# Kernel tuning notes

Measured on AMD Instinct MI355X. Metric: run time of the kernel, lower is better.

Reference implementation:

```python
import jax, jax.numpy as jnp
from jax import lax
import numpy as np

D_MODEL = 1024
BATCH = 16
SEQ = 256
DEPTH = 2
DEC_BATCH = 2
DEC_SEQ = 2048

GRID_W = 64
EXPAND = 2
D_INNER = EXPAND * D_MODEL
D_A = D_INNER // 2
DK_A = 128
H_A = D_A // DK_A
DV_A = D_A // H_A
D_B = D_INNER // 2
HS_B = 64
H_B = D_B // HS_B
R_DECAY = 64
R_ICL = 64
D_C = D_INNER
H_C = 4
DH_C = D_C // H_C
CHUNK_A = 32
CHUNK_C = 64
N_EVEN = (DEPTH + 1) // 2
N_ODD = DEPTH // 2
SHIFT_W_B = 3 * D_B + 2 * R_DECAY + 2 * R_ICL
IN_EVEN = 5 * D_A + SHIFT_W_B + D_B
IN_ODD = 5 * D_C + 4 * H_C
EPS = 1e-6
GN_EPS_B = 64e-5
F32 = jnp.float32


def _split(x, sizes):
    return jnp.split(x, np.cumsum(sizes)[:-1].tolist(), axis=-1)


def _rms_norm(x, g):
    xf = x.astype(F32)
    y = xf * lax.rsqrt(jnp.mean(xf * xf, axis=-1, keepdims=True) + EPS)
    return (y * g.astype(F32)).astype(x.dtype)


def _head_rms(y, g):
    b, t = y.shape[:2]
    y = y * lax.rsqrt(jnp.mean(y * y, axis=-1, keepdims=True) + EPS)
    return y.reshape(b, t, -1) * g.astype(F32)


def _head_group_norm(y, g, bias):
    b, t = y.shape[:2]
    yc = y - jnp.mean(y, axis=-1, keepdims=True)
    yn = yc * lax.rsqrt(jnp.mean(yc * yc, axis=-1, keepdims=True) + GN_EPS_B)
    return yn.reshape(b, t, -1) * g.astype(F32) + bias.astype(F32)


def _ada(cond, w, b):
    m = jax.nn.silu(cond) @ w + b
    shift, scale, gate = jnp.split(m, 3, axis=-1)
    return shift[:, None], scale[:, None], gate[:, None]


def _centred_shift(p, mu):
    prev = jnp.pad(p[:, :-1], ((0, 0), (1, 0), (0, 0)))
    nxt = jnp.pad(p[:, 1:], ((0, 0), (0, 1), (0, 0)))
    return p + mu[0] * (prev - p) + mu[1] * (nxt - p)


def _flip(a):
    return jnp.flip(a, axis=1)


def _to_chunks(a, L):
    b, t = a.shape[:2]
    a = a.reshape((b, t // L, L) + a.shape[2:])
    return jnp.moveaxis(jnp.moveaxis(a, 1, 0), 2, 3)


def _from_chunks(a):
    a = jnp.moveaxis(jnp.moveaxis(a, 3, 2), 0, 1)
    return a.reshape((a.shape[0], a.shape[1] * a.shape[2]) + a.shape[3:])


def _hgrn2_chunked(q, k, v, log_f, s0):
    L = CHUNK_A
    causal = jnp.tril(jnp.ones((L, L), dtype=bool))[:, :, None]

    def step(S, blk):
        qc, kc, vc, gc = blk
        b = jnp.cumsum(gc, axis=2)
        o = jnp.einsum("bhtd,bhde->bhte", qc * jnp.exp(b), S)
        rel = jnp.where(causal, b[:, :, :, None, :] - b[:, :, None, :, :], -jnp.inf)
        att = jnp.einsum("bhtd,bhsd,bhtsd->bhts", qc, kc, jnp.exp(rel))
        o = o + jnp.einsum("bhts,bhse->bhte", att, vc)
        b_end = b[:, :, -1:, :]
        S = jnp.exp(b_end[:, :, 0, :, None]) * S + jnp.einsum("bhsd,bhse->bhde", kc * jnp.exp(b_end - b), vc)
        return S, o

    S, o = lax.scan(step, s0, tuple(_to_chunks(a, L) for a in (q, k, v, log_f)))
    return _from_chunks(o), S


def _rwkv7_scan(r, log_w, k, v, kk, a, s0):
    def step(S, inp):
        rt, lwt, kt, vt, kkt, at = inp
        sa = jnp.einsum("bhvk,bhk->bhv", S, kkt)
        S = (S * jnp.exp(lwt)[:, :, None, :] - sa[..., None] * (kkt * at)[:, :, None, :]
             + vt[..., None] * kt[:, :, None, :])
        return S, jnp.einsum("bhvk,bhk->bhv", S, rt)

    S, y = lax.scan(step, s0, tuple(jnp.moveaxis(t, 1, 0) for t in (r, log_w, k, v, kk, a)))
    return jnp.moveaxis(y, 0, 1), S


def _mlstm_chunked(q, k, v, log_i, log_f, C0, n0, m0):
    L = CHUNK_C
    causal = jnp.tril(jnp.ones((L, L), dtype=bool))

    def step(carry, blk):
        C, n, m = carry
        qc, kc, vc, ic, fc = blk
        b = jnp.cumsum(fc, axis=-1)
        log_d = jnp.where(causal, b[..., :, None] - b[..., None, :] + ic[..., None, :], -jnp.inf)
        log_prev = b + m[..., None]
        m_t = jnp.maximum(log_prev, jnp.max(log_d, axis=-1))
        w_prev = jnp.exp(log_prev - m_t)
        s = jnp.einsum("bhtd,bhsd->bhts", qc, kc) * jnp.exp(log_d - m_t[..., None])
        num = w_prev[..., None] * jnp.einsum("bhtd,bhde->bhte", qc, C) + jnp.einsum("bhts,bhse->bhte", s, vc)
        den = w_prev * jnp.einsum("bhtd,bhd->bht", qc, n) + jnp.sum(s, axis=-1)
        h = num / jnp.maximum(jnp.abs(den), jnp.exp(-m_t))[..., None]
        log_s = b[..., -1:] - b + ic
        m_new = jnp.maximum(b[..., -1] + m, jnp.max(log_s, axis=-1))
        w_s = jnp.exp(log_s - m_new[..., None])
        w_old = jnp.exp(b[..., -1] + m - m_new)
        C = w_old[..., None, None] * C + jnp.einsum("bhs,bhsd,bhse->bhde", w_s, kc, vc)
        n = w_old[..., None] * n + jnp.einsum("bhs,bhsd->bhd", w_s, kc)
        return (C, n, m_new), h

    (C, n, m), h = lax.scan(step, (C0, n0, m0), tuple(_to_chunks(a, L) for a in (q, k, v, log_i, log_f)))
    return _from_chunks(h), C, n, m


def _short_conv(x, w, b, rows):
    bsz, t, ch = x.shape
    w = w.astype(x.dtype)
    if rows is None:
        y = lax.conv_general_dilated(x, w[1][:, None, :], (1,), "SAME",
                                     dimension_numbers=("NWC", "WIO", "NWC"), feature_group_count=ch)
    else:
        y = lax.conv_general_dilated(x.reshape(bsz, rows, GRID_W, ch), w[:, :, None, :], (1, 1), "SAME",
                                     dimension_numbers=("NHWC", "HWIO", "NHWC"),
                                     feature_group_count=ch).reshape(bsz, t, ch)
    return y + b.astype(x.dtype)


def _hgrn_rwkv_mixer(h, w_in, w_out, lb, hg_g, mu, w0, w2, a0, a2, k_k, k_a, r_k, gn_g, gn_b, s_hgrn, s_rwkv):
    bsz, t, _ = h.shape
    q_a, i_a, ff_a, fb_a, z_a, sh_in, z_b = _split(h @ w_in, [D_A] * 5 + [SHIFT_W_B, D_B])
    heads = lambda a, nh: a.astype(F32).reshape(bsz, t, nh, -1)
    lb = lb.astype(F32)
    q = heads(q_a, H_A)
    v_a = heads(i_a, H_A)

    def hgrn_gate(f_pre):
        f = lb + (1.0 - lb) * jax.nn.sigmoid(f_pre.astype(F32))
        return heads(jnp.log(f), H_A), heads(1.0 - f, H_A)

    lf_f, k_f = hgrn_gate(ff_a)
    lf_b, k_b = hgrn_gate(fb_a)
    s_hgrn = s_hgrn.astype(F32)
    o_f, sa_f = _hgrn2_chunked(q, k_f, v_a, lf_f, s_hgrn[:, 0])
    o_b, sa_b = _hgrn2_chunked(_flip(q), _flip(k_b), _flip(v_a), _flip(lf_b), s_hgrn[:, 1])
    out_a = _head_rms(o_f + _flip(o_b), hg_g) * jax.nn.silu(z_a.astype(F32))
    sh = _centred_shift(sh_in.astype(F32), mu.astype(F32))
    r, k, v, wl_f, wl_b, al_f, al_b = _split(sh, [D_B] * 3 + [R_DECAY] * 2 + [R_ICL] * 2)
    kk = heads(k * k_k, H_B)
    kk = kk / jnp.maximum(jnp.sqrt(jnp.sum(kk * kk, axis=-1, keepdims=True)), 1e-12)
    r_h = heads(r, H_B)
    v_h = heads(v, H_B)
    s_rwkv = s_rwkv.astype(F32)

    def rwkv_dir(wl, al, d, rev):
        u = w0[d] + jnp.tanh(wl) @ w2[d]
        log_w = heads(-jnp.exp(-jax.nn.softplus(-u) - 0.5), H_B)
        a = jax.nn.sigmoid(a0[d] + al @ a2[d])
        kd = k * (1.0 + (a - 1.0) * k_a)
        a, kd = heads(a, H_B), heads(kd, H_B)
        bonus = jnp.sum(r_h * kd * r_k, axis=-1, keepdims=True) * v_h
        seq = (r_h, log_w, kd, v_h, kk, a)
        if rev:
            seq = tuple(_flip(x) for x in seq)
        y, s = _rwkv7_scan(*seq, s_rwkv[:, d])
        return (_flip(y) if rev else y), bonus, s

    y_f, bo_f, sr_f = rwkv_dir(wl_f, al_f, 0, False)
    y_b, bo_b, sr_b = rwkv_dir(wl_b, al_b, 1, True)
    out_b = (_head_group_norm(y_f + y_b, gn_g, gn_b) + (bo_f + bo_b).reshape(bsz, t, -1)) * jax.nn.silu(z_b.astype(F32))
    out = jnp.concatenate([out_a, out_b], axis=-1).astype(h.dtype) @ w_out
    return out, jnp.stack([sa_f, sa_b], axis=1), jnp.stack([sr_f, sr_b], axis=1)


def _mlstm_mixer(h, w_in, w_out, conv_w, conv_b, gate_b, norm_g, s_c, s_n, s_m, rows):
    bsz, t, _ = h.shape
    qk, v, o, z, gates = _split(h @ w_in, [2 * D_C, D_C, D_C, D_C, 4 * H_C])
    qk = jax.nn.silu(_short_conv(qk, conv_w, conv_b, rows)).astype(F32)
    heads = lambda a: a.astype(F32).reshape(bsz, t, H_C, DH_C)
    q = heads(qk[..., :D_C])
    k = heads(qk[..., D_C:]) * (DH_C ** -0.5)
    v = heads(v)
    g = gates.astype(F32).reshape(bsz, t, 4, H_C) + gate_b.astype(F32)
    s_c, s_n, s_m = s_c.astype(F32), s_n.astype(F32), s_m.astype(F32)

    def run(d, rev):
        seq = (q, k, v, g[:, :, d], jax.nn.log_sigmoid(g[:, :, 2 + d]))
        if rev:
            seq = tuple(_flip(a) for a in seq)
        hd, C, n, m = _mlstm_chunked(*seq, s_c[:, d], s_n[:, d], s_m[:, d])
        return (_flip(hd) if rev else hd), C, n, m

    h_f, c_f, n_f, m_f = run(0, False)
    h_b, c_b, n_b, m_b = run(1, True)
    y = jax.nn.sigmoid(heads(o)) * (h_f + h_b)
    y = _head_rms(y, norm_g) * jax.nn.silu(z.astype(F32))
    return (y.astype(h.dtype) @ w_out, jnp.stack([c_f, c_b], axis=1),
            jnp.stack([n_f, n_b], axis=1), jnp.stack([m_f, m_b], axis=1))


def setup_inputs(seed: int = 0) -> dict:
    key = jax.random.key(seed)
    ks = iter(jax.random.split(key, 48))
    nrm = lambda shape, s: jax.random.normal(next(ks), shape, F32) * s
    inp = {}
    inp["x_prompt"] = nrm((BATCH, SEQ, D_MODEL), 1.0)
    inp["x_sample"] = nrm((DEC_BATCH, DEC_SEQ, D_MODEL), 1.0)
    inp["c"] = nrm((DEC_BATCH, D_MODEL), 1.0)
    inp["state_hgrn"] = nrm((DEC_BATCH, N_EVEN, 2, H_A, DK_A, DV_A), 0.3)
    inp["state_rwkv"] = nrm((DEC_BATCH, N_EVEN, 2, H_B, HS_B, HS_B), 0.1)
    inp["state_mlstm_C"] = nrm((DEC_BATCH, N_ODD, 2, H_C, DH_C, DH_C), 0.05)
    inp["state_mlstm_n"] = nrm((DEC_BATCH, N_ODD, 2, H_C, DH_C), 0.1)
# ... rest of the reference not shown
```

## Files before the change

### kernel.hip

```cpp
#include <hip/hip_runtime.h>
#include <cstdio>
#include <cstdint>

#define LAS __attribute__((address_space(3)))
#define GAS __attribute__((address_space(1)))
typedef unsigned short bf16_t;
typedef short bf16x8 __attribute__((ext_vector_type(8)));
typedef float f32x4 __attribute__((ext_vector_type(4)));
typedef float f32x2 __attribute__((ext_vector_type(2)));
typedef unsigned u32x4 __attribute__((ext_vector_type(4)));
typedef unsigned u32x2 __attribute__((ext_vector_type(2)));

namespace pg8 {
#define PG8_LAS __attribute__((address_space(3)))
constexpr int BM = 256, BK = 64, HALF = 128, HTB = HALF * BK * 2, STAGE_BYTES = 8 * HTB, NXCD = 8, WGM = 8;

__host__ __device__ __forceinline__ int lds_byte(int r, int c) { const int st = (r >> 4) * 2 + (c >> 5), rr = r & 15, cc = c & 31, ob = rr * 64 + cc * 2; return st * 1024 + (ob ^ (((ob >> 9) & 1) << 5)); }
__host__ __device__ __forceinline__ void stage_rc(int b, int& R, int& C) { const int st = b / 1024, sb = b % 1024, swz = sb ^ (((sb >> 9) & 1) << 5); R = (st >> 1) * 16 + swz / 64; C = (st & 1) * 32 + (swz % 64) / 2; }
__host__ __device__ __forceinline__ int perm32(int rho) { const int n = rho >> 4, i = rho & 15; return 8 * (i >> 2) + 4 * n + (i & 3); }

struct Unit { int pm, pn, ks; };
struct Gemm { const bf16_t* A; const bf16_t* Bt; int M, N, K, ld; };

struct StaticOrder {
// ... 532 lines not shown
__device__ __forceinline__ void hgrn_pre_load(const Args& a, int tid, int gtb, int h, int dir, unsigned (&pq)[8], unsigned (&pf)[8]) {
    const bf16_t* P = (const bf16_t*)(a.ws + WS_PROJ);
    const int m0 = gtb * 32, ch = tid & 127, tq = tid >> 7; const int fcol = (dir ? 3072 : 2048) + h * 128 + ch;
#pragma unroll
    for (int i = 0; i < 8; ++i) { const int ii = 8 * tq + i; const int t = dir ? 31 - ii : ii; const bf16_t* row = P + (size_t)(m0 + t) * IN_EVEN; pq[i] = row[h * 128 + ch]; pf[i] = row[fcol]; }
}
__device__ __forceinline__ void hgrn_pre_job(const Args& a, LAS unsigned char* lds, int tid, int gtb, int h, int dir, const unsigned (&pq)[8], const unsigned (&pf)[8]) {
    bf16_t* QA = (bf16_t*)(a.ws + (dir ? WS_HQA1 : WS_HQA0)); bf16_t* KT = (bf16_t*)(a.ws + (dir ? WS_HKT1 : WS_HKT0));
    float* SC = (float*)(a.ws + WS_HSC) + (size_t)(dir * 256 + gtb) * 3072;
    const int m0 = gtb * 32, ch = tid & 127, tq = tid >> 7;
    LAS unsigned char* Qi = lds + HP_QA; LAS unsigned char* Ki = lds + HP_KT; LAS float* tot = (LAS float*)(lds + HP_TOT);
    const float l0 = a.in[15][h * 128 + ch], l1 = a.in[15][1024 + h * 128 + ch];
    const float lb = 1.f / (1.f + __expf(l1 - l0));
    float bl[8], kv[8]; float run = 0.f;
#pragma unroll
    for (int i = 0; i < 8; ++i) { const float f = lb + (1.f - lb) * sigm(bflo(pf[i])); run += __logf(f); bl[i] = run; kv[i] = 1.f - f; }
    tot[tq * 128 + ch] = run;
    __syncthreads();
    { const float t0 = tot[ch], t1 = tot[128 + ch], t2 = tot[256 + ch], t3 = tot[384 + ch];
      const float off = tq == 0 ? 0.f : (tq == 1 ? t0 : (tq == 2 ? t0 + t1 : t0 + t1 + t2));
      const float bmid = t0 + t1, bend = (t0 + t1) + (t2 + t3);
#pragma unroll
      for (int i = 0; i < 8; ++i) { const float b = off + bl[i]; const int s = 8 * tq + i;
          const float ek = __expf(bmid - b), ea = __builtin_amdgcn_rcpf(ek);
          *(LAS unsigned short*)(Qi + s * 272 + ch * 2) = (unsigned short)f2bf(bflo(pq[i]) * ea);
          *(LAS unsigned short*)(Ki + s * 272 + ch * 2) = (unsigned short)f2bf(kv[i] * ek); }
      if (tq == 0) { SC[h * 128 + ch] = __expf(bmid); SC[1024 + h * 128 + ch] = __expf(bend); SC[2048 + h * 128 + ch] = __expf(bend - bmid); } }
    __syncthreads();
    { const int s = tid >> 4, dc = tid & 15; const size_t o = (size_t)(m0 + s) * 1024 + h * 128 + dc * 8;
      *(u32x4*)(QA + o) = *(const LAS u32x4*)(Qi + s * 272 + dc * 16); *(u32x4*)(KT + o) = *(const LAS u32x4*)(Ki + s * 272 + dc * 16); }
    __syncthreads();
}
__device__ __forceinline__ void hgrn_pre_bundle(const Args& a, LAS unsigned char* lds, int tid, int job0) {
    unsigned qA[8], fA[8], qB[8], fB[8];
#define HP_DEC(j) ((j) >> 4), (((j) >> 1) & 7), ((j) & 1)
    hgrn_pre_load(a, tid, HP_DEC(job0), qA, fA);
#pragma unroll 1
    for (int i = 0; i < 16; i += 2) {
        hgrn_pre_load(a, tid, HP_DEC(job0 + i + 1), qB, fB);
        hgrn_pre_job(a, lds, tid, HP_DEC(job0 + i), qA, fA);
        if (i + 2 < 16) hgrn_pre_load(a, tid, HP_DEC(job0 + i + 2), qA, fA);
        hgrn_pre_job(a, lds, tid, HP_DEC(job0 + i + 1), qB, fB);
    }
#undef HP_DEC
}

constexpr int HG_IMG = 0  , HG_ST = 52224, HG_PM = 87040;
typedef short s16x4h __attribute__((ext_vector_type(4)));
__device__ __forceinline__ bf16x8 tr_frag(const LAS unsigned char* img, int row0, int col0, int q, int r16) {
    const LAS unsigned char* p = img + (row0 + 8 * q + (r16 >> 2)) * 272 + (col0 + 4 * (r16 & 3)) * 2;
    const s16x4h t0 = __builtin_amdgcn_ds_read_tr16_b64_v4i16((LAS s16x4h*)p), t1 = __builtin_amdgcn_ds_read_tr16_b64_v4i16((LAS s16x4h*)(p + 4 * 272));
    return (bf16x8){t0[0], t0[1], t0[2], t0[3], t1[0], t1[1], t1[2], t1[3]};
}
__device__ __forceinline__ void hgrn_task(const Args& a, LAS unsigned char* lds, int tid, int seq, int is_sample, int dir, int h) {
    const bf16_t* P = (const bf16_t*)(a.ws + WS_PROJ);
    const bf16_t* QA = (const bf16_t*)(a.ws + (dir ? WS_HQA1 : WS_HQA0)); const bf16_t* KT = (const bf16_t*)(a.ws + (dir ? WS_HKT1 : WS_HKT0));
    const float* SCb = (const float*)(a.ws + WS_HSC) + (size_t)dir * 256 * 3072;
    bf16_t* O = (bf16_t*)(a.ws + (dir ? WS_OB : WS_OF));
    const int T = is_sample ? 2048 : 256, base = is_sample ? 4096 + seq * 2048 : seq * 256, nch = T / 32, gtb0 = base / 32;
    const int lane = tid & 63, w = __builtin_amdgcn_readfirstlane(tid >> 6), q = lane >> 4, r16 = lane & 15;
    LAS unsigned char* St = lds + HG_ST; LAS unsigned char* Pm = lds + HG_PM;
    f32x4 Sacc[8];
    if (is_sample) { const float* s0 = a.in[3] + ((size_t)((seq * 2 + dir) * 8 + h) * 128) * 128;
#pragma unroll
        for (int j = 0; j < 8; ++j)
#pragma unroll
            for (int r = 0; r < 4; ++r) Sacc[j][r] = s0[(size_t)(16 * w + 4 * q + r) * 128 + 16 * j + r16];
    } else {
#pragma unroll
        for (int j = 0; j < 8; ++j) Sacc[j] = (f32x4){0.f, 0.f, 0.f, 0.f};
    }
#define HG_GTB(c) (gtb0 + (dir ? nch - 1 - (c) : (c)))
#define HG_SCAL(dst, c, which) do { const float* sp = SCb + (size_t)HG_GTB(c) * 3072 + (which) * 1024 + h * 128 + 16 * w + 4 * q; const f32x4 v4 = *(const f32x4*)sp; dst[0] = v4.x; dst[1] = v4.y; dst[2] = v4.z; dst[3] = v4.w; } while (0)
#define HG_STORE_ST(scl) do { _Pragma("unroll") for (int j = 0; j < 8; ++j) { u32x2 pk; pk.x = pk2(Sacc[j][0] * scl[0], Sacc[j][1] * scl[1]); pk.y = pk2(Sacc[j][2] * scl[2], Sacc[j][3] * scl[3]); \
        *(LAS u32x2*)(St + (16 * j + r16) * 272 + (16 * w + 4 * q) * 2) = pk; } } while (0)
    const int ps = tid >> 4, pdc = tid & 15;
#define HG_LOADIMG(rq, rk, rv, c) do { const int gb = HG_GTB(c); const size_t o = (size_t)(gb * 32 + ps) * 1024 + h * 128 + pdc * 8; rq = *(const u32x4*)(QA + o); rk = *(const u32x4*)(KT + o); \
        rv = *(const u32x4*)(P + (size_t)(gb * 32 + (dir ? 31 - ps : ps)) * IN_EVEN + 1024 + h * 128 + pdc * 8); } while (0)
#define HG_WRITE(rq, rk, rv, buf) do { LAS unsigned char* ib = lds + HG_IMG + (buf) * 26112 + ps * 272 + pdc * 16; *(LAS u32x4*)ib = rq; *(LAS u32x4*)(ib + 8704) = rk; *(LAS u32x4*)(ib + 17408) = rv; } while (0)
#define HG_BUNDLE(X, c) do { if ((c) < nch) { HG_SCAL(ebe##X, c, 1); HG_SCAL(ecc##X, c, 2); if ((c) + 1 < nch) { HG_SCAL(ebm##X, (c) + 1, 0); HG_LOADIMG(rq##X, rk##X, rv##X, (c) + 1); } } } while (0)
    u32x4 rqA, rkA, rvA, rqB, rkB, rvB; float ebeA[4], eccA[4], ebmA[4], ebeB[4], eccB[4], ebmB[4];
    rqA = rkA = rvA = rqB = rkB = rvB = (u32x4){0u, 0u, 0u, 0u};
#pragma unroll
    for (int r = 0; r < 4; ++r) { ebeA[r] = eccA[r] = ebmA[r] = ebeB[r] = eccB[r] = ebmB[r] = 0.f; }
    { float e0[4]; HG_SCAL(e0, 0, 0); u32x4 q0, k0, v0; HG_LOADIMG(q0, k0, v0, 0); HG_STORE_ST(e0); HG_WRITE(q0, k0, v0, 0); }
    HG_BUNDLE(A, 0); HG_BUNDLE(B, 1);
#define HG_CHUNK(X, c) do { \
        const LAS unsigned char* Qi = lds + HG_IMG + ((c) & 1) * 26112; const LAS unsigned char* Ki = Qi + 8704; const LAS unsigned char* Vi = Qi + 17408; \
        __syncthreads();                                             \
        if (w < 3) { const int tt = w > 0 ? 1 : 0, ss = w == 2 ? 1 : 0; \
            f32x4 s4 = (f32x4){0.f, 0.f, 0.f, 0.f}; \
            _Pragma("unroll") for (int ks = 0; ks < 4; ++ks) { const bf16x8 af = *(const LAS bf16x8*)(Qi + (16 * tt + r16) * 272 + (32 * ks + 8 * q) * 2); const bf16x8 bf = *(const LAS bf16x8*)(Ki + (16 * ss + r16) * 272 + (32 * ks + 8 * q) * 2); \
                s4 = __builtin_amdgcn_mfma_f32_16x16x32_bf16(af, bf, s4, 0, 0, 0); } \
            _Pragma("unroll") for (int r = 0; r < 4; ++r) { const int trow = 16 * tt + 4 * q + r, scol = 16 * ss + r16; \
                *(LAS unsigned short*)(Pm + trow * 80 + scol * 2) = (unsigned short)((scol <= trow) ? f2bf(s4[r]) : 0u); } \
        } else if (w == 3) { \
            _Pragma("unroll") for (int r = 0; r < 4; ++r) *(LAS unsigned short*)(Pm + (4 * q + r) * 80 + (16 + r16) * 2) = (unsigned short)0; \
        } \
        f32x4 oacc[2]; \
        _Pragma("unroll") for (int tt = 0; tt < 2; ++tt) { oacc[tt] = (f32x4){0.f, 0.f, 0.f, 0.f}; \
            _Pragma("unroll") for (int ks = 0; ks < 4; ++ks) { const bf16x8 af = *(const LAS bf16x8*)(Qi + (16 * tt + r16) * 272 + (32 * ks + 8 * q) * 2); const bf16x8 bf = *(const LAS bf16x8*)(St + (16 * w + r16) * 272 + (32 * ks + 8 * q) * 2); \
                oacc[tt] = __builtin_amdgcn_mfma_f32_16x16x32_bf16(af, bf, oacc[tt], 0, 0, 0); } } \
        bf16x8 vf[8]; \
        _Pragma("unroll") for (int j = 0; j < 8; ++j) vf[j] = tr_frag(Vi, 0, 16 * j, q, r16); \
        const bf16x8 kta = tr_frag(Ki, 0, 16 * w, q, r16); \
        __syncthreads();                                             \
        { const bf16x8 vown = tr_frag(Vi, 0, 16 * w, q, r16);        \
          _Pragma("unroll") for (int tt = 0; tt < 2; ++tt) { const bf16x8 pf_ = *(const LAS bf16x8*)(Pm + (16 * tt + r16) * 80 + q * 16); \
              oacc[tt] = __builtin_amdgcn_mfma_f32_16x16x32_bf16(pf_, vown, oacc[tt], 0, 0, 0); \
              _Pragma("unroll") for (int r = 0; r < 4; ++r) { const int ii = (c) * 32 + 16 * tt + 4 * q + r; const int t = dir ? (T - 1 - ii) : ii; \
                  O[(size_t)(base + t) * 1024 + h * 128 + 16 * w + r16] = (bf16_t)f2bf(oacc[tt][r]); } } } \
        _Pragma("unroll") for (int j = 0; j < 8; ++j) { f32x4 t4 = (f32x4){0.f, 0.f, 0.f, 0.f}; t4 = __builtin_amdgcn_mfma_f32_16x16x32_bf16(kta, vf[j], t4, 0, 0, 0); \
            _Pragma("unroll") for (int r = 0; r < 4; ++r) Sacc[j][r] = ebe##X[r] * Sacc[j][r] + ecc##X[r] * t4[r]; } \
        if ((c) + 1 < nch) { HG_STORE_ST(ebm##X); HG_WRITE(rq##X, rk##X, rv##X, ((c) + 1) & 1); } \
        HG_BUNDLE(X, (c) + 2); \
    } while (0)
    for (int c = 0; c < nch; c += 2) { HG_CHUNK(A, c); HG_CHUNK(B, c + 1); }
#undef HG_CHUNK
#undef HG_BUNDLE
#undef HG_LOADIMG
#undef HG_WRITE
#undef HG_SCAL
#undef HG_GTB
#undef HG_STORE_ST
    if (!is_sample) { float* so = a.out + OUT_HGRN + ((size_t)((seq * 2 + dir) * 8 + h) * 128) * 128;
#pragma unroll
        for (int j = 0; j < 8; ++j)
#pragma unroll
            for (int r = 0; r < 4; ++r) so[(size_t)(16 * w + 4 * q + r) * 128 + 16 * j + r16] = Sacc[j][r]; }
    __syncthreads();
}

__device__ __forceinline__ void rwkv_scan_wave(const Args& a, LAS unsigned char* wl, int lane, int rid, int is_sample, int vt) {
    const int h = rid & 15, dir = (rid >> 4) & 1, seq = rid >> 5;
    const int T = is_sample ? 2048 : 256, base = is_sample ? 4096 + seq * 2048 : seq * 256;
    const int nblk = T / 32, gtb0 = base / 32;
    const int q = lane >> 4, r16 = lane & 15;
    LAS unsigned char* SA = wl; LAS unsigned char* UA = wl + 2304;
    bf16_t* Y = (bf16_t*)(a.ws + (dir ? WS_YB : WS_YF));
    f32x4 S[4];
    if (is_sample) { const float* sp = a.in[4] + (size_t)((seq * 2 + dir) * 16 + h) * 4096;
#pragma unroll
        for (int kt = 0; kt < 4; ++kt)
#pragma unroll
            for (int r = 0; r < 4; ++r) S[kt][r] = sp[(size_t)(16 * vt + 4 * q + r) * 64 + 16 * kt + r16];
    } else {
#pragma unroll
        for (int kt = 0; kt < 4; ++kt) S[kt] = (f32x4){0.f, 0.f, 0.f, 0.f};
    }
#define RW_REC(c) (a.ws + WS_RWREC + (size_t)(((gtb0 + (dir ? nblk - 1 - (c) : (c))) * 16 + h) * 2 + dir) * RW_RECSZ)
#define RW_FR(rec, f) (*(const bf16x8*)((rec) + (f) * 1024 + lane * 16))
    bf16x8 Kf[4], Rf[4], Tf[2], TAf[2], B1f[2], B2f[2], Af[4], Bf[4], VA; float we[4];
    { const unsigned char* rec = RW_REC(0);
#pragma unroll
      for (int x = 0; x < 4; ++x) { Kf[x] = RW_FR(rec, x); Rf[x] = RW_FR(rec, 4 + x); Af[x] = RW_FR(rec, 16 + x); Bf[x] = RW_FR(rec, 20 + x); we[x] = *(const float*)(rec + 28672 + (16 * x + r16) * 4); }
#pragma unroll
      for (int x = 0; x < 2; ++x) { Tf[x] = RW_FR(rec, 8 + x); TAf[x] = RW_FR(rec, 10 + x); B1f[x] = RW_FR(rec, 12 + x); B2f[x] = RW_FR(rec, 14 + x); }
      VA = RW_FR(rec, 24 + vt); }
    for (int c = 0; c < nblk; ++c) {
        const unsigned char* nrec = RW_REC(c + 1 < nblk ? c + 1 : c);
        const bf16x8 VAn = RW_FR(nrec, 24 + vt);
#pragma unroll
        for (int kt = 0; kt < 4; ++kt)
#pragma unroll
            for (int r = 0; r < 4; ++r) *(LAS unsigned short*)(SA + (4 * q + r) * 144 + (16 * kt + r16) * 2) = (unsigned short)f2bf(S[kt][r]);
        const bf16x8 sa0 = *(const LAS bf16x8*)(SA + r16 * 144 + (8 * q) * 2), sa1 = *(const LAS bf16x8*)(SA + r16 * 144 + (32 + 8 * q) * 2);
        f32x4 ut[2], yt[2];
#pragma unroll
        for (int jt = 0; jt < 2; ++jt) { ut[jt] = (f32x4){0.f, 0.f, 0.f, 0.f}; yt[jt] = ut[jt];
            ut[jt] = __builtin_amdgcn_mfma_f32_16x16x32_bf16(sa0, Kf[jt * 2], ut[jt], 0, 0, 0); ut[jt] = __builtin_amdgcn_mfma_f32_16x16x32_bf16(sa1, Kf[jt * 2 + 1], ut[jt], 0, 0, 0);
            yt[jt] = __builtin_amdgcn_mfma_f32_16x16x32_bf16(sa0, Rf[jt * 2], yt[jt], 0, 0, 0); yt[jt] = __builtin_amdgcn_mfma_f32_16x16x32_bf16(sa1, Rf[jt * 2 + 1], yt[jt], 0, 0, 0); }
#pragma unroll
        for (int x = 0; x < 4; ++x) { Kf[x] = RW_FR(nrec, x); Rf[x] = RW_FR(nrec, 4 + x); }
#pragma unroll
        for (int jt = 0; jt < 2; ++jt)
#pragma unroll
            for (int r = 0; r < 4; ++r) *(LAS unsigned short*)(UA + (4 * q + r) * 80 + (16 * jt + r16) * 2) = (unsigned short)f2bf(ut[jt][r]);
        const bf16x8 ua0 = *(const LAS bf16x8*)(UA + r16 * 80 + 8 * q * 2);
        f32x4 u2[2];
#pragma unroll
        for (int jt = 0; jt < 2; ++jt) { u2[jt] = (f32x4){0.f, 0.f, 0.f, 0.f};
            u2[jt] = __builtin_amdgcn_mfma_f32_16x16x32_bf16(ua0, Tf[jt], u2[jt], 0, 0, 0); u2[jt] = __builtin_amdgcn_mfma_f32_16x16x32_bf16(VA, TAf[jt], u2[jt], 0, 0, 0); }
#pragma unroll
        for (int x = 0; x < 2; ++x) { Tf[x] = RW_FR(nrec, 8 + x); TAf[x] = RW_FR(nrec, 10 + x); }
#pragma unroll
        for (int jt = 0; jt < 2; ++jt)
#pragma unroll
            for (int r = 0; r < 4; ++r) *(LAS unsigned short*)(UA + (4 * q + r) * 80 + (16 * jt + r16) * 2) = (unsigned short)f2bf(u2[jt][r]);
        const bf16x8 ua1 = *(const LAS bf16x8*)(UA + r16 * 80 + 8 * q * 2);
#pragma unroll
        for (int jt = 0; jt < 2; ++jt) { yt[jt] = __builtin_amdgcn_mfma_f32_16x16x32_bf16(ua1, B1f[jt], yt[jt], 0, 0, 0); yt[jt] = __builtin_amdgcn_mfma_f32_16x16x32_bf16(VA, B2f[jt], yt[jt], 0, 0, 0); }
#pragma unroll
        for (int x = 0; x < 2; ++x) { B1f[x] = RW_FR(nrec, 12 + x); B2f[x] = RW_FR(nrec, 14 + x); }
        { const int tb = dir ? nblk - 1 - c : c;
#pragma unroll
          for (int jt = 0; jt < 2; ++jt) { const int j = 16 * jt + r16; const int tl = dir ? 31 - j : j;
              *(u32x2*)(Y + (size_t)(base + tb * 32 + tl) * 1024 + h * 64 + 16 * vt + 4 * q) = (u32x2){pk2(yt[jt][0], yt[jt][1]), pk2(yt[jt][2], yt[jt][3])}; } }
#pragma unroll
        for (int kt = 0; kt < 4; ++kt) { S[kt] *= we[kt];
            S[kt] = __builtin_amdgcn_mfma_f32_16x16x32_bf16(ua1, Af[kt], S[kt], 0, 0, 0); S[kt] = __builtin_amdgcn_mfma_f32_16x16x32_bf16(VA, Bf[kt], S[kt], 0, 0, 0); }
#pragma unroll
        for (int x = 0; x < 4; ++x) { Af[x] = RW_FR(nrec, 16 + x); Bf[x] = RW_FR(nrec, 20 + x); we[x] = *(const float*)(nrec + 28672 + (16 * x + r16) * 4); }
        VA = VAn;
    }
#undef RW_REC
#undef RW_FR
    if (!is_sample) { float* so = a.out + OUT_RWKV + (size_t)((seq * 2 + dir) * 16 + h) * 4096;
#pragma unroll
        for (int kt = 0; kt < 4; ++kt)
#pragma unroll
            for (int r = 0; r < 4; ++r) so[(size_t)(16 * vt + 4 * q + r) * 64 + 16 * kt + r16] = S[kt][r]; }
}

__device__ __forceinline__ int queue_pop(unsigned* head, volatile LAS unsigned* slot, int tid) {
    __syncthreads();
    if (tid == 0) slot[0] = __hip_atomic_fetch_add(head, 1u, __ATOMIC_RELAXED, __HIP_MEMORY_SCOPE_AGENT);
    __syncthreads();
    return (int)slot[0];
}

__device__ __forceinline__ void phase_scans_even(const Args& a, LAS unsigned char* lds, int tid, int qoff) {
    unsigned* head = (unsigned*)(a.ws + WS_CTL) + CW_Q0 + qoff;
    volatile LAS unsigned* slot = (volatile LAS unsigned*)(lds + MISC_OFF);
    const int lane = tid & 63, wave = __builtin_amdgcn_readfirstlane(tid >> 6);
    for (;;) {
        int task = queue_pop(head, slot, tid);
        if (task >= 1376) break;
        if (task >= 96 && task < 864) { LAS float* scr = (LAS float*)(lds + wave * 16384); const int r = (task - 96) * 8 + wave;
            if (r < 5120) p0_transpose_item(a.in[27], IN_ODD, 1024, 320, (bf16_t*)(a.ws + WS_WINO), scr, r, lane);
            else p0_transpose_item(a.in[28], 1024, 2048, 32, (bf16_t*)(a.ws + WS_WOUTO), scr, r - 5120, lane);
            continue; }
        if (task >= 864) task -= 768;
        const bool is_h = task < 32 || (task >= 96 && task < 352);
        if (is_h) { const int is_sample = task < 32; const int k = is_sample ? task : task - 96; hgrn_task(a, lds, tid, k >> 4, is_sample, (k >> 3) & 1, k & 7); }
        else if (task < 96) { if (wave < 4) rwkv_scan_wave(a, lds + wave * 4096, lane, task - 32, 1, wave); }
        else rwkv_scan_wave(a, lds + wave * 4096, lane, 2 * (task - 352) + (wave >> 2), 0, wave & 3);
    }
}

__device__ __forceinline__ void phase_combine_even(const Args& a, int lane, int wave, int G) {
    const int gw = blockIdx.x * NWAVES + wave, NGW = G * NWAVES;
    const bf16_t* OF = (const bf16_t*)(a.ws + WS_OF); const bf16_t* OB = (const bf16_t*)(a.ws + WS_OB);
    const bf16_t* YF = (const bf16_t*)(a.ws + WS_YF); const bf16_t* YB = (const bf16_t*)(a.ws + WS_YB);
    const bf16_t* P = (const bf16_t*)(a.ws + WS_PROJ); const bf16_t* V = (const bf16_t*)(a.ws + WS_V); const float* BS = (const float*)(a.ws + WS_BS);
    bf16_t* Yo = (bf16_t*)(a.ws + WS_Y);
    const int c0 = 16 * lane, hh = lane >> 2;
    f32x4 hg4[4], gg4[4], gb4[4];
#pragma unroll
    for (int q = 0; q < 4; ++q) { hg4[q] = *(const f32x4*)(a.in[16] + c0 + 4 * q); gg4[q] = *(const f32x4*)(a.in[25] + c0 + 4 * q); gb4[q] = *(const f32x4*)(a.in[26] + c0 + 4 * q); }
    for (int m = gw; m < NTOK; m += NGW) {
        f32x4 of[4], ob[4], yf[4], yb[4]; u32x4 za[2], zb[2], vv[2], rof[2], rob[2], ryf[2], ryb[2];
#pragma unroll
        for (int x = 0; x < 2; ++x) { rof[x] = *(const u32x4*)(OF + (size_t)m * 1024 + c0 + 8 * x); rob[x] = *(const u32x4*)(OB + (size_t)m * 1024 + c0 + 8 * x);
            ryf[x] = *(const u32x4*)(YF + (size_t)m * 1024 + c0 + 8 * x); ryb[x] = *(const u32x4*)(YB + (size_t)m * 1024 + c0 + 8 * x); }
#pragma unroll
        for (int x = 0; x < 2; ++x) { za[x] = *(const u32x4*)(P + (size_t)m * IN_EVEN + 4096 + c0 + 8 * x); zb[x] = *(const u32x4*)(P + (size_t)m * IN_EVEN + 8448 + c0 + 8 * x); vv[x] = *(const u32x4*)(V + (size_t)m * 1024 + c0 + 8 * x); }
#pragma unroll
        for (int q = 0; q < 4; ++q) { const int x = q >> 1, j = (q & 1) * 2;
            of[q] = (f32x4){bflo(rof[x][j]), bfhi(rof[x][j]), bflo(rof[x][j + 1]), bfhi(rof[x][j + 1])}; ob[q] = (f32x4){bflo(rob[x][j]), bfhi(rob[x][j]), bflo(rob[x][j + 1]), bfhi(rob[x][j + 1])};
            yf[q] = (f32x4){bflo(ryf[x][j]), bfhi(ryf[x][j]), bflo(ryf[x][j + 1]), bfhi(ryf[x][j + 1])}; yb[q] = (f32x4){bflo(ryb[x][j]), bfhi(ryb[x][j]), bflo(ryb[x][j + 1]), bfhi(ryb[x][j + 1])}; }
        const float bon = BS[(size_t)m * 16 + hh] + BS[(size_t)NTOK * 16 + (size_t)m * 16 + hh];
        float ss = 0.f;
#pragma unroll
        for (int q = 0; q < 4; ++q) { of[q] = of[q] + ob[q]; ss += (of[q].x * of[q].x + of[q].y * of[q].y) + (of[q].z * of[q].z + of[q].w * of[q].w); }
        const float rs = rsqrtf(oct_sum(ss) * (1.f / 128.f) + EPS);
        { unsigned w[8];
#pragma unroll
          for (int q = 0; q < 4; ++q) { const unsigned z01 = za[q >> 1][(q & 1) * 2], z23 = za[q >> 1][(q & 1) * 2 + 1]; const f32x4 o = of[q] * rs * hg4[q];
              w[2 * q] = pk2(o.x * silu(bflo(z01)), o.y * silu(bfhi(z01))); w[2 * q + 1] = pk2(o.z * silu(bflo(z23)), o.w * silu(bfhi(z23))); }
          u32x4* dst = (u32x4*)(Yo + (size_t)m * 2048 + c0);
          dst[0] = (u32x4){w[0], w[1], w[2], w[3]}; dst[1] = (u32x4){w[4], w[5], w[6], w[7]}; }
        float sm = 0.f;
#pragma unroll
        for (int q = 0; q < 4; ++q) { yf[q] = yf[q] + yb[q]; sm += (yf[q].x + yf[q].y) + (yf[q].z + yf[q].w); }
        const float mean = quad_sum(sm) * (1.f / 64.f); float sq = 0.f;
#pragma unroll
        for (int q = 0; q < 4; ++q) { yf[q] = yf[q] - mean; sq += (yf[q].x * yf[q].x + yf[q].y * yf[q].y) + (yf[q].z * yf[q].z + yf[q].w * yf[q].w); }
        const float rg = rsqrtf(quad_sum(sq) * (1.f / 64.f) + GN_EPS);
        { unsigned w[8];
#pragma unroll
          for (int q = 0; q < 4; ++q) { const unsigned z01 = zb[q >> 1][(q & 1) * 2], z23 = zb[q >> 1][(q & 1) * 2 + 1], v01 = vv[q >> 1][(q & 1) * 2], v23 = vv[q >> 1][(q & 1) * 2 + 1];
              const f32x4 g = yf[q] * rg * gg4[q] + gb4[q];
              w[2 * q] = pk2((g.x + bon * bflo(v01)) * silu(bflo(z01)), (g.y + bon * bfhi(v01)) * silu(bfhi(z01)));
              w[2 * q + 1] = pk2((g.z + bon * bflo(v23)) * silu(bflo(z23)), (g.w + bon * bfhi(v23)) * silu(bfhi(z23))); }
          u32x4* dst = (u32x4*)(Yo + (size_t)m * 2048 + 1024 + c0);
          dst[0] = (u32x4){w[0], w[1], w[2], w[3]}; dst[1] = (u32x4){w[4], w[5], w[6], w[7]}; }
    }
}

// ... 504 lines not shown
```

Baseline: 1.320 ms.

## Split sample HGRN scans into two halves and stage RWKV records in LDS

Each sample HGRN scan (64 chunks) becomes two tasks. The second-half task first rebuilds the state cheaply by running a state-only recurrence over the first 32 chunks, with no output computation, and then runs the full chunk loop over its own half. This doubles the parallelism of the long sample scans at the price of redundant state work. The RWKV scan is rewritten as a block-level routine that cooperatively loads per-chunk record fragments into double-buffered LDS, so each fragment is fetched once per block instead of once per wave. That adds a barrier per step. The task queue numbering is remapped to fit the new task counts.

```diff
diff --git a/kernel.hip b/kernel.hip
--- a/kernel.hip
+++ b/kernel.hip
@@ -608,12 +608,13 @@
     const s16x4h t0 = __builtin_amdgcn_ds_read_tr16_b64_v4i16((LAS s16x4h*)p), t1 = __builtin_amdgcn_ds_read_tr16_b64_v4i16((LAS s16x4h*)(p + 4 * 272));
     return (bf16x8){t0[0], t0[1], t0[2], t0[3], t1[0], t1[1], t1[2], t1[3]};
 }
-__device__ __forceinline__ void hgrn_task(const Args& a, LAS unsigned char* lds, int tid, int seq, int is_sample, int dir, int h) {
+__device__ __forceinline__ void hgrn_task(const Args& a, LAS unsigned char* lds, int tid, int seq, int is_sample, int dir, int h, int half) {
     const bf16_t* P = (const bf16_t*)(a.ws + WS_PROJ);
     const bf16_t* QA = (const bf16_t*)(a.ws + (dir ? WS_HQA1 : WS_HQA0)); const bf16_t* KT = (const bf16_t*)(a.ws + (dir ? WS_HKT1 : WS_HKT0));
     const float* SCb = (const float*)(a.ws + WS_HSC) + (size_t)dir * 256 * 3072;
     bf16_t* O = (bf16_t*)(a.ws + (dir ? WS_OB : WS_OF));
     const int T = is_sample ? 2048 : 256, base = is_sample ? 4096 + seq * 2048 : seq * 256, nch = T / 32, gtb0 = base / 32;
+    const int cbeg = is_sample ? half * 32 : 0, cend = is_sample ? cbeg + 32 : nch;
     const int lane = tid & 63, w = __builtin_amdgcn_readfirstlane(tid >> 6), q = lane >> 4, r16 = lane & 15;
     LAS unsigned char* St = lds + HG_ST; LAS unsigned char* Pm = lds + HG_PM;
     f32x4 Sacc[8];
@@ -634,13 +635,34 @@
 #define HG_LOADIMG(rq, rk, rv, c) do { const int gb = HG_GTB(c); const size_t o = (size_t)(gb * 32 + ps) * 1024 + h * 128 + pdc * 8; rq = *(const u32x4*)(QA + o); rk = *(const u32x4*)(KT + o); \
         rv = *(const u32x4*)(P + (size_t)(gb * 32 + (dir ? 31 - ps : ps)) * IN_EVEN + 1024 + h * 128 + pdc * 8); } while (0)
 #define HG_WRITE(rq, rk, rv, buf) do { LAS unsigned char* ib = lds + HG_IMG + (buf) * 26112 + ps * 272 + pdc * 16; *(LAS u32x4*)ib = rq; *(LAS u32x4*)(ib + 8704) = rk; *(LAS u32x4*)(ib + 17408) = rv; } while (0)
-#define HG_BUNDLE(X, c) do { if ((c) < nch) { HG_SCAL(ebe##X, c, 1); HG_SCAL(ecc##X, c, 2); if ((c) + 1 < nch) { HG_SCAL(ebm##X, (c) + 1, 0); HG_LOADIMG(rq##X, rk##X, rv##X, (c) + 1); } } } while (0)
+#define HG_BUNDLE(X, c) do { if ((c) < cend) { HG_SCAL(ebe##X, c, 1); HG_SCAL(ecc##X, c, 2); if ((c) + 1 < cend) { HG_SCAL(ebm##X, (c) + 1, 0); HG_LOADIMG(rq##X, rk##X, rv##X, (c) + 1); } } } while (0)
     u32x4 rqA, rkA, rvA, rqB, rkB, rvB; float ebeA[4], eccA[4], ebmA[4], ebeB[4], eccB[4], ebmB[4];
     rqA = rkA = rvA = rqB = rkB = rvB = (u32x4){0u, 0u, 0u, 0u};
 #pragma unroll
     for (int r = 0; r < 4; ++r) { ebeA[r] = eccA[r] = ebmA[r] = ebeB[r] = eccB[r] = ebmB[r] = 0.f; }
-    { float e0[4]; HG_SCAL(e0, 0, 0); u32x4 q0, k0, v0; HG_LOADIMG(q0, k0, v0, 0); HG_STORE_ST(e0); HG_WRITE(q0, k0, v0, 0); }
-    HG_BUNDLE(A, 0); HG_BUNDLE(B, 1);
+    if (cbeg > 0) {
+#define HG_LOADKV(rk, rv, c) do { const int gb = HG_GTB(c); rk = *(const u32x4*)(KT + (size_t)(gb * 32 + ps) * 1024 + h * 128 + pdc * 8); \
+        rv = *(const u32x4*)(P + (size_t)(gb * 32 + (dir ? 31 - ps : ps)) * IN_EVEN + 1024 + h * 128 + pdc * 8); } while (0)
+#define HG_WRITEKV(rk, rv, buf) do { LAS unsigned char* ib = lds + HG_IMG + (buf) * 26112 + ps * 272 + pdc * 16; *(LAS u32x4*)(ib + 8704) = rk; *(LAS u32x4*)(ib + 17408) = rv; } while (0)
+#define HG_LBUNDLE(X, c) do { if ((c) < cbeg) { HG_SCAL(ebe##X, c, 1); HG_SCAL(ecc##X, c, 2); if ((c) + 1 < cbeg) HG_LOADKV(rk##X, rv##X, (c) + 1); } } while (0)
+#define HG_LIGHT(X, c) do { const LAS unsigned char* Ki = lds + HG_IMG + ((c) & 1) * 26112 + 8704; const LAS unsigned char* Vi = Ki + 8704; \
+        __syncthreads(); \
+        const bf16x8 kta = tr_frag(Ki, 0, 16 * w, q, r16); \
+        _Pragma("unroll") for (int j = 0; j < 8; ++j) { const bf16x8 vfj = tr_frag(Vi, 0, 16 * j, q, r16); f32x4 t4 = (f32x4){0.f, 0.f, 0.f, 0.f}; t4 = __builtin_amdgcn_mfma_f32_16x16x32_bf16(kta, vfj, t4, 0, 0, 0); \
+            _Pragma("unroll") for (int r = 0; r < 4; ++r) Sacc[j][r] = ebe##X[r] * Sacc[j][r] + ecc##X[r] * t4[r]; } \
+        if ((c) + 1 < cbeg) HG_WRITEKV(rk##X, rv##X, ((c) + 1) & 1); \
+        HG_LBUNDLE(X, (c) + 2); } while (0)
+        { u32x4 k0, v0; HG_LOADKV(k0, v0, 0); HG_WRITEKV(k0, v0, 0); }
+        HG_LBUNDLE(A, 0); HG_LBUNDLE(B, 1);
+#pragma unroll 1
+        for (int c = 0; c < cbeg; c += 2) { HG_LIGHT(A, c); HG_LIGHT(B, c + 1); }
+#undef HG_LIGHT
+#undef HG_LBUNDLE
+#undef HG_WRITEKV
+#undef HG_LOADKV
+    }
+    { float e0[4]; HG_SCAL(e0, cbeg, 0); u32x4 q0, k0, v0; HG_LOADIMG(q0, k0, v0, cbeg); HG_STORE_ST(e0); HG_WRITE(q0, k0, v0, 0); }
+    HG_BUNDLE(A, cbeg); HG_BUNDLE(B, cbeg + 1);
 #define HG_CHUNK(X, c) do { \
         const LAS unsigned char* Qi = lds + HG_IMG + ((c) & 1) * 26112; const LAS unsigned char* Ki = Qi + 8704; const LAS unsigned char* Vi = Qi + 17408; \
         __syncthreads();                                             \
@@ -668,10 +690,10 @@
                   O[(size_t)(base + t) * 1024 + h * 128 + 16 * w + r16] = (bf16_t)f2bf(oacc[tt][r]); } } } \
         _Pragma("unroll") for (int j = 0; j < 8; ++j) { f32x4 t4 = (f32x4){0.f, 0.f, 0.f, 0.f}; t4 = __builtin_amdgcn_mfma_f32_16x16x32_bf16(kta, vf[j], t4, 0, 0, 0); \
             _Pragma("unroll") for (int r = 0; r < 4; ++r) Sacc[j][r] = ebe##X[r] * Sacc[j][r] + ecc##X[r] * t4[r]; } \
-        if ((c) + 1 < nch) { HG_STORE_ST(ebm##X); HG_WRITE(rq##X, rk##X, rv##X, ((c) + 1) & 1); } \
+        if ((c) + 1 < cend) { HG_STORE_ST(ebm##X); HG_WRITE(rq##X, rk##X, rv##X, ((c) + 1) & 1); } \
         HG_BUNDLE(X, (c) + 2); \
     } while (0)
-    for (int c = 0; c < nch; c += 2) { HG_CHUNK(A, c); HG_CHUNK(B, c + 1); }
+    for (int c = cbeg; c < cend; c += 2) { HG_CHUNK(A, c); HG_CHUNK(B, c + 1); }
 #undef HG_CHUNK
 #undef HG_BUNDLE
 #undef HG_LOADIMG
@@ -687,12 +709,18 @@
     __syncthreads();
 }
 
-__device__ __forceinline__ void rwkv_scan_wave(const Args& a, LAS unsigned char* wl, int lane, int rid, int is_sample, int vt) {
-    const int h = rid & 15, dir = (rid >> 4) & 1, seq = rid >> 5;
+constexpr int RWS_STAGE = 32768;
+__device__ __forceinline__ void rwkv_scan_block(const Args& a, LAS unsigned char* lds, int tid, int rid0, int nrec, int is_sample) {
+    const int lane = tid & 63, wave = __builtin_amdgcn_readfirstlane(tid >> 6);
+    const int rsel = nrec == 2 ? wave >> 2 : 0, vt = wave & 3, nf = 3 * nrec;
+    const bool comp = nrec == 2 || wave < 4;
+    const int lf0 = nrec == 2 ? vt * 6 : wave * 3;
+    const int rid = rid0 + rsel, h = rid & 15, dir = (rid >> 4) & 1, seq = rid >> 5;
     const int T = is_sample ? 2048 : 256, base = is_sample ? 4096 + seq * 2048 : seq * 256;
     const int nblk = T / 32, gtb0 = base / 32;
     const int q = lane >> 4, r16 = lane & 15;
-    LAS unsigned char* SA = wl; LAS unsigned char* UA = wl + 2304;
+    LAS unsigned char* SA = lds + wave * 4096; LAS unsigned char* UA = SA + 2304;
+    LAS unsigned char* stg = lds + RWS_STAGE + rsel * 24576 + lane * 16;
     bf16_t* Y = (bf16_t*)(a.ws + (dir ? WS_YB : WS_YF));
     f32x4 S[4];
     if (is_sample) { const float* sp = a.in[4] + (size_t)((seq * 2 + dir) * 16 + h) * 4096;
@@ -706,59 +734,55 @@
     }
 #define RW_REC(c) (a.ws + WS_RWREC + (size_t)(((gtb0 + (dir ? nblk - 1 - (c) : (c))) * 16 + h) * 2 + dir) * RW_RECSZ)
 #define RW_FR(rec, f) (*(const bf16x8*)((rec) + (f) * 1024 + lane * 16))
-    bf16x8 Kf[4], Rf[4], Tf[2], TAf[2], B1f[2], B2f[2], Af[4], Bf[4], VA; float we[4];
-    { const unsigned char* rec = RW_REC(0);
-#pragma unroll
-      for (int x = 0; x < 4; ++x) { Kf[x] = RW_FR(rec, x); Rf[x] = RW_FR(rec, 4 + x); Af[x] = RW_FR(rec, 16 + x); Bf[x] = RW_FR(rec, 20 + x); we[x] = *(const float*)(rec + 28672 + (16 * x + r16) * 4); }
-#pragma unroll
-      for (int x = 0; x < 2; ++x) { Tf[x] = RW_FR(rec, 8 + x); TAf[x] = RW_FR(rec, 10 + x); B1f[x] = RW_FR(rec, 12 + x); B2f[x] = RW_FR(rec, 14 + x); }
-      VA = RW_FR(rec, 24 + vt); }
-    for (int c = 0; c < nblk; ++c) {
-        const unsigned char* nrec = RW_REC(c + 1 < nblk ? c + 1 : c);
-        const bf16x8 VAn = RW_FR(nrec, 24 + vt);
-#pragma unroll
-        for (int kt = 0; kt < 4; ++kt)
-#pragma unroll
-            for (int r = 0; r < 4; ++r) *(LAS unsigned short*)(SA + (4 * q + r) * 144 + (16 * kt + r16) * 2) = (unsigned short)f2bf(S[kt][r]);
-        const bf16x8 sa0 = *(const LAS bf16x8*)(SA + r16 * 144 + (8 * q) * 2), sa1 = *(const LAS bf16x8*)(SA + r16 * 144 + (32 + 8 * q) * 2);
-        f32x4 ut[2], yt[2];
-#pragma unroll
-        for (int jt = 0; jt < 2; ++jt) { ut[jt] = (f32x4){0.f, 0.f, 0.f, 0.f}; yt[jt] = ut[jt];
-            ut[jt] = __builtin_amdgcn_mfma_f32_16x16x32_bf16(sa0, Kf[jt * 2], ut[jt], 0, 0, 0); ut[jt] = __builtin_amdgcn_mfma_f32_16x16x32_bf16(sa1, Kf[jt * 2 + 1], ut[jt], 0, 0, 0);
-            yt[jt] = __builtin_amdgcn_mfma_f32_16x16x32_bf16(sa0, Rf[jt * 2], yt[jt], 0, 0, 0); yt[jt] = __builtin_amdgcn_mfma_f32_16x16x32_bf16(sa1, Rf[jt * 2 + 1], yt[jt], 0, 0, 0); }
-#pragma unroll
-        for (int x = 0; x < 4; ++x) { Kf[x] = RW_FR(nrec, x); Rf[x] = RW_FR(nrec, 4 + x); }
-#pragma unroll
-        for (int jt = 0; jt < 2; ++jt)
-#pragma unroll
-            for (int r = 0; r < 4; ++r) *(LAS unsigned short*)(UA + (4 * q + r) * 80 + (16 * jt + r16) * 2) = (unsigned short)f2bf(ut[jt][r]);
-        const bf16x8 ua0 = *(const LAS bf16x8*)(UA + r16 * 80 + 8 * q * 2);
-        f32x4 u2[2];
-#pragma unroll
-        for (int jt = 0; jt < 2; ++jt) { u2[jt] = (f32x4){0.f, 0.f, 0.f, 0.f};
-            u2[jt] = __builtin_amdgcn_mfma_f32_16x16x32_bf16(ua0, Tf[jt], u2[jt], 0, 0, 0); u2[jt] = __builtin_amdgcn_mfma_f32_16x16x32_bf16(VA, TAf[jt], u2[jt], 0, 0, 0); }
-#pragma unroll
-        for (int x = 0; x < 2; ++x) { Tf[x] = RW_FR(nrec, 8 + x); TAf[x] = RW_FR(nrec, 10 + x); }
-#pragma unroll
-        for (int jt = 0; jt < 2; ++jt)
-#pragma unroll
-            for (int r = 0; r < 4; ++r) *(LAS unsigned short*)(UA + (4 * q + r) * 80 + (16 * jt + r16) * 2) = (unsigned short)f2bf(u2[jt][r]);
-        const bf16x8 ua1 = *(const LAS bf16x8*)(UA + r16 * 80 + 8 * q * 2);
-#pragma unroll
-        for (int jt = 0; jt < 2; ++jt) { yt[jt] = __builtin_amdgcn_mfma_f32_16x16x32_bf16(ua1, B1f[jt], yt[jt], 0, 0, 0); yt[jt] = __builtin_amdgcn_mfma_f32_16x16x32_bf16(VA, B2f[jt], yt[jt], 0, 0, 0); }
-#pragma unroll
-        for (int x = 0; x < 2; ++x) { B1f[x] = RW_FR(nrec, 12 + x); B2f[x] = RW_FR(nrec, 14 + x); }
-        { const int tb = dir ? nblk - 1 - c : c;
-#pragma unroll
-          for (int jt = 0; jt < 2; ++jt) { const int j = 16 * jt + r16; const int tl = dir ? 31 - j : j;
-              *(u32x2*)(Y + (size_t)(base + tb * 32 + tl) * 1024 + h * 64 + 16 * vt + 4 * q) = (u32x2){pk2(yt[jt][0], yt[jt][1]), pk2(yt[jt][2], yt[jt][3])}; } }
-#pragma unroll
-        for (int kt = 0; kt < 4; ++kt) { S[kt] *= we[kt];
-            S[kt] = __builtin_amdgcn_mfma_f32_16x16x32_bf16(ua1, Af[kt], S[kt], 0, 0, 0); S[kt] = __builtin_amdgcn_mfma_f32_16x16x32_bf16(VA, Bf[kt], S[kt], 0, 0, 0); }
-#pragma unroll
-        for (int x = 0; x < 4; ++x) { Af[x] = RW_FR(nrec, 16 + x); Bf[x] = RW_FR(nrec, 20 + x); we[x] = *(const float*)(nrec + 28672 + (16 * x + r16) * 4); }
-        VA = VAn;
-    }
+#define RW_LF(buf, f) (*(const LAS bf16x8*)(stg + (buf) * 49152 + (f) * 1024))
+#define RW_GLOAD(g, rec) do { _Pragma("unroll") for (int i_ = 0; i_ < 6; ++i_) if (i_ < nf) g[i_] = *(const u32x4*)((rec) + (lf0 + i_) * 1024 + lane * 16); } while (0)
+#define RW_GWRITE(g, buf) do { _Pragma("unroll") for (int i_ = 0; i_ < 6; ++i_) if (i_ < nf) *(LAS u32x4*)(stg + (buf) * 49152 + (lf0 + i_) * 1024) = g[i_]; } while (0)
+    u32x4 gA[6], gB[6]; bf16x8 VA; float we[4];
+#pragma unroll
+    for (int i = 0; i < 6; ++i) { gA[i] = (u32x4){0u, 0u, 0u, 0u}; gB[i] = gA[i]; }
+    { const unsigned char* rec0 = RW_REC(0); const unsigned char* rec1 = RW_REC(1);
+      RW_GLOAD(gB, rec0); RW_GLOAD(gA, rec1);
+      VA = RW_FR(rec0, 24 + vt);
+#pragma unroll
+      for (int x = 0; x < 4; ++x) we[x] = *(const float*)(rec0 + 28672 + (16 * x + r16) * 4);
+      RW_GWRITE(gB, 0); }
+    __syncthreads();
+#define RW_STEP(GX, GY, c) do { \
+        const unsigned char* nrec1 = RW_REC((c) + 1 < nblk ? (c) + 1 : nblk - 1); const unsigned char* nrec2 = RW_REC((c) + 2 < nblk ? (c) + 2 : nblk - 1); \
+        const bf16x8 VAn = RW_FR(nrec1, 24 + vt); float wen[4]; \
+        _Pragma("unroll") for (int x = 0; x < 4; ++x) wen[x] = *(const float*)(nrec1 + 28672 + (16 * x + r16) * 4); \
+        RW_GLOAD(GY, nrec2); \
+        if (comp) { const int bf_ = (c) & 1; \
+            _Pragma("unroll") for (int kt = 0; kt < 4; ++kt) _Pragma("unroll") for (int r = 0; r < 4; ++r) *(LAS unsigned short*)(SA + (4 * q + r) * 144 + (16 * kt + r16) * 2) = (unsigned short)f2bf(S[kt][r]); \
+            const bf16x8 sa0 = *(const LAS bf16x8*)(SA + r16 * 144 + (8 * q) * 2), sa1 = *(const LAS bf16x8*)(SA + r16 * 144 + (32 + 8 * q) * 2); \
+            f32x4 ut[2], yt[2]; \
+            _Pragma("unroll") for (int jt = 0; jt < 2; ++jt) { ut[jt] = (f32x4){0.f, 0.f, 0.f, 0.f}; yt[jt] = ut[jt]; \
+                ut[jt] = __builtin_amdgcn_mfma_f32_16x16x32_bf16(sa0, RW_LF(bf_, jt * 2), ut[jt], 0, 0, 0); ut[jt] = __builtin_amdgcn_mfma_f32_16x16x32_bf16(sa1, RW_LF(bf_, jt * 2 + 1), ut[jt], 0, 0, 0); \
+                yt[jt] = __builtin_amdgcn_mfma_f32_16x16x32_bf16(sa0, RW_LF(bf_, 4 + jt * 2), yt[jt], 0, 0, 0); yt[jt] = __builtin_amdgcn_mfma_f32_16x16x32_bf16(sa1, RW_LF(bf_, 4 + jt * 2 + 1), yt[jt], 0, 0, 0); } \
+            _Pragma("unroll") for (int jt = 0; jt < 2; ++jt) _Pragma("unroll") for (int r = 0; r < 4; ++r) *(LAS unsigned short*)(UA + (4 * q + r) * 80 + (16 * jt + r16) * 2) = (unsigned short)f2bf(ut[jt][r]); \
+            const bf16x8 ua0 = *(const LAS bf16x8*)(UA + r16 * 80 + 8 * q * 2); \
+            f32x4 u2[2]; \
+            _Pragma("unroll") for (int jt = 0; jt < 2; ++jt) { u2[jt] = (f32x4){0.f, 0.f, 0.f, 0.f}; \
+                u2[jt] = __builtin_amdgcn_mfma_f32_16x16x32_bf16(ua0, RW_LF(bf_, 8 + jt), u2[jt], 0, 0, 0); u2[jt] = __builtin_amdgcn_mfma_f32_16x16x32_bf16(VA, RW_LF(bf_, 10 + jt), u2[jt], 0, 0, 0); } \
+            _Pragma("unroll") for (int jt = 0; jt < 2; ++jt) _Pragma("unroll") for (int r = 0; r < 4; ++r) *(LAS unsigned short*)(UA + (4 * q + r) * 80 + (16 * jt + r16) * 2) = (unsigned short)f2bf(u2[jt][r]); \
+            const bf16x8 ua1 = *(const LAS bf16x8*)(UA + r16 * 80 + 8 * q * 2); \
+            _Pragma("unroll") for (int jt = 0; jt < 2; ++jt) { yt[jt] = __builtin_amdgcn_mfma_f32_16x16x32_bf16(ua1, RW_LF(bf_, 12 + jt), yt[jt], 0, 0, 0); yt[jt] = __builtin_amdgcn_mfma_f32_16x16x32_bf16(VA, RW_LF(bf_, 14 + jt), yt[jt], 0, 0, 0); } \
+            { const int tb = dir ? nblk - 1 - (c) : (c); \
+              _Pragma("unroll") for (int jt = 0; jt < 2; ++jt) { const int j = 16 * jt + r16; const int tl = dir ? 31 - j : j; \
+                  *(u32x2*)(Y + (size_t)(base + tb * 32 + tl) * 1024 + h * 64 + 16 * vt + 4 * q) = (u32x2){pk2(yt[jt][0], yt[jt][1]), pk2(yt[jt][2], yt[jt][3])}; } } \
+            _Pragma("unroll") for (int kt = 0; kt < 4; ++kt) { S[kt] *= we[kt]; \
+                S[kt] = __builtin_amdgcn_mfma_f32_16x16x32_bf16(ua1, RW_LF(bf_, 16 + kt), S[kt], 0, 0, 0); S[kt] = __builtin_amdgcn_mfma_f32_16x16x32_bf16(VA, RW_LF(bf_, 20 + kt), S[kt], 0, 0, 0); } \
+        } \
+        RW_GWRITE(GX, ((c) + 1) & 1); \
+        __syncthreads(); \
+        VA = VAn; \
+        _Pragma("unroll") for (int x = 0; x < 4; ++x) we[x] = wen[x]; \
+    } while (0)
+    for (int c = 0; c < nblk; c += 2) { RW_STEP(gA, gB, c); RW_STEP(gB, gA, c + 1); }
+#undef RW_STEP
+#undef RW_GLOAD
+#undef RW_GWRITE
+#undef RW_LF
 #undef RW_REC
 #undef RW_FR
     if (!is_sample) { float* so = a.out + OUT_RWKV + (size_t)((seq * 2 + dir) * 16 + h) * 4096;
@@ -781,16 +805,14 @@
     const int lane = tid & 63, wave = __builtin_amdgcn_readfirstlane(tid >> 6);
     for (;;) {
         int task = queue_pop(head, slot, tid);
-        if (task >= 1376) break;
-        if (task >= 96 && task < 864) { LAS float* scr = (LAS float*)(lds + wave * 16384); const int r = (task - 96) * 8 + wave;
+        if (task >= 1408) break;
+        if (task >= 128 && task < 896) { LAS float* scr = (LAS float*)(lds + wave * 16384); const int r = (task - 128) * 8 + wave;
             if (r < 5120) p0_transpose_item(a.in[27], IN_ODD, 1024, 320, (bf16_t*)(a.ws + WS_WINO), scr, r, lane);
             else p0_transpose_item(a.in[28], 1024, 2048, 32, (bf16_t*)(a.ws + WS_WOUTO), scr, r - 5120, lane);
             continue; }
-        if (task >= 864) task -= 768;
-        const bool is_h = task < 32 || (task >= 96 && task < 352);
-        if (is_h) { const int is_sample = task < 32; const int k = is_sample ? task : task - 96; hgrn_task(a, lds, tid, k >> 4, is_sample, (k >> 3) & 1, k & 7); }
-        else if (task < 96) { if (wave < 4) rwkv_scan_wave(a, lds + wave * 4096, lane, task - 32, 1, wave); }
-        else rwkv_scan_wave(a, lds + wave * 4096, lane, 2 * (task - 352) + (wave >> 2), 0, wave & 3);
+        const bool is_h = task < 64 || (task >= 896 && task < 1152);
+        if (is_h) { const int is_sample = task < 64; const int k = is_sample ? task & 31 : task - 896; hgrn_task(a, lds, tid, k >> 4, is_sample, (k >> 3) & 1, k & 7, 1 - (task >> 5)); }
+        else { const int is_sample = task < 128; rwkv_scan_block(a, lds, tid, is_sample ? task - 64 : 2 * (task - 1152), is_sample ? 1 : 2, is_sample); }
     }
 }
 
```

After: 1.282 ms. 2.9% less time.
